# Performance work log

Measured on AMD Instinct MI355X. Metric: run time of the kernel, lower is better.

The kernel has to match this reference:

```python
"""One post-norm DeepNorm hybrid decoder layer with parallel head groups.

The mixing width is split into two head groups that read the same input x:
  group A: causal sliding-window (128) grouped-query attention with learned
           per-head attention sinks, computed in banded 128-query blocks;
  group B: DSA-style sparse attention. A lightweight indexer scores every
           causal key, I[t,s] = sum_h w[t,h] * relu(q_idx[t,h] . k_idx[s]).
           Each query keeps the top min(256, L/4) keys, gathers them and
           attends to them with shared-key/value (MQA) attention.
Each group's output is multiplied by a SiLU gate path of the group's width.
The gated outputs are concatenated and passed through one output projection.
The layer output is LayerNorm(alpha * x + y).

Inputs:
  x          (BATCH, SEQ, D_MODEL) float32
  positions  (BATCH, SEQ) int32
  per-layer parameters, each stacked over DEPTH.
Output:      (BATCH, SEQ, D_MODEL)
"""
import jax, jax.numpy as jnp
from jax import lax
import numpy as np

D_MODEL = 1024
BATCH = 2
SEQ = 8192
DEPTH = 1

HEAD_DIM = 64
D_MIX = D_MODEL
SWA_WIDTH = D_MIX // 2
SWA_Q_HEADS = SWA_WIDTH // HEAD_DIM
SWA_KV_HEADS = 2
SWA_GROUP = SWA_Q_HEADS // SWA_KV_HEADS
DSA_WIDTH = D_MIX - SWA_WIDTH
DSA_Q_HEADS = DSA_WIDTH // HEAD_DIM
IDX_HEADS = 4
IDX_DIM = 64
WINDOW = 128
BLOCK = 128
TOPK_MAX = 256
ROPE_THETA = 10000.0
LN_EPS = 1e-5
ALPHA = (2.0 * DEPTH) ** 0.25
BETA = (8.0 * DEPTH) ** -0.25
COLUMN_SIZES = (
    SWA_Q_HEADS * HEAD_DIM,
    SWA_KV_HEADS * HEAD_DIM,
    SWA_KV_HEADS * HEAD_DIM,
    SWA_WIDTH,
    DSA_Q_HEADS * HEAD_DIM,
    HEAD_DIM,
    HEAD_DIM,
    DSA_WIDTH,
    IDX_HEADS * IDX_DIM,
    IDX_DIM,
    IDX_HEADS,
)
VALUE_COLUMNS = (2, 6)
N_COLS = sum(COLUMN_SIZES)


def rope(x, pos):
    d = x.shape[-1]
    inv = ROPE_THETA ** (-jnp.arange(0, d, 2, dtype=jnp.float32) / d)
    ang = pos.astype(jnp.float32)[:, :, None, None] * inv
    cos, sin = jnp.cos(ang), jnp.sin(ang)
    x1, x2 = jnp.split(x.astype(jnp.float32), 2, axis=-1)
    return jnp.concatenate([x1 * cos - x2 * sin, x2 * cos + x1 * sin], axis=-1).astype(x.dtype)


def layer_norm(x, g, b):
    xf = x.astype(jnp.float32)
    mu = jnp.mean(xf, axis=-1, keepdims=True)
    var = jnp.mean(jnp.square(xf - mu), axis=-1, keepdims=True)
    y = (xf - mu) * lax.rsqrt(var + LN_EPS) * g.astype(jnp.float32) + b.astype(jnp.float32)
    return y.astype(x.dtype)


def sliding_window_sink_attention(q, k, v, sinks):
    b, s, _, d = q.shape
    nb = s // BLOCK
    qb = q.reshape(b, nb, BLOCK, SWA_KV_HEADS, SWA_GROUP, d)

    def with_prev(t):
        t = t.reshape(b, nb, BLOCK, SWA_KV_HEADS, d)
        prev = jnp.pad(t[:, :-1], ((0, 0), (1, 0), (0, 0), (0, 0), (0, 0)))
        return jnp.concatenate([prev, t], axis=2)

    kk, vv = with_prev(k), with_prev(v)
    logits = jnp.einsum('bnqgrd,bnkgd->bngrqk', qb, kk).astype(jnp.float32) * (d ** -0.5)
    blk = jnp.arange(nb)[:, None, None]
    qpos = blk * BLOCK + jnp.arange(BLOCK)[None, :, None]
    kpos = (blk - 1) * BLOCK + jnp.arange(2 * BLOCK)[None, None, :]
    rel = qpos - kpos
    mask = (rel >= 0) & (rel < WINDOW) & (kpos >= 0)
    logits = jnp.where(mask[None, :, None, None], logits, -jnp.inf)
    sink = jnp.broadcast_to(
        sinks.astype(jnp.float32).reshape(SWA_KV_HEADS, SWA_GROUP)[None, None, :, :, None, None],
        logits.shape[:-1] + (1,))
    probs = jax.nn.softmax(jnp.concatenate([logits, sink], axis=-1), axis=-1)[..., :-1]
    out = jnp.einsum('bngrqk,bnkgd->bnqgrd', probs.astype(v.dtype), vv)
    return out.reshape(b, s, SWA_Q_HEADS * d)


def dsa_sparse_attention(q, k, v, q_idx, k_idx, w_idx):
    b, s, h, d = q.shape
    n_sel = min(TOPK_MAX, s // 4)
    nb = s // BLOCK
    key_pos = jnp.arange(s)

    def to_blocks(t):
        return jnp.moveaxis(t.reshape((b, nb, BLOCK) + t.shape[2:]), 1, 0)

    def one_block(args):
        qb, qib, wb, tpos = args
        rel = jax.nn.relu(jnp.einsum('bqhd,bsd->bqhs', qib, k_idx).astype(jnp.float32))
        score = jnp.einsum('bqhs,bqh->bqs', rel, wb.astype(jnp.float32))
        causal = key_pos[None, :] <= tpos[:, None]
        score = jnp.where(causal[None], score, -jnp.inf)
        _, idx = lax.top_k(score, n_sel)
        k_sel = jax.vmap(lambda kk, ii: kk[ii])(k, idx)
        v_sel = jax.vmap(lambda vv, ii: vv[ii])(v, idx)
        logits = jnp.einsum('bqhd,bqkd->bhqk', qb, k_sel).astype(jnp.float32) * (d ** -0.5)
        valid = idx <= tpos[None, :, None]
        logits = jnp.where(valid[:, None], logits, -jnp.inf)
        p = jax.nn.softmax(logits, axis=-1).astype(v.dtype)
        return jnp.einsum('bhqk,bqkd->bqhd', p, v_sel)

    qpos = jnp.arange(s).reshape(nb, BLOCK)
    out = lax.map(one_block, (to_blocks(q), to_blocks(q_idx), to_blocks(w_idx), qpos))
    return jnp.moveaxis(out, 0, 1).reshape(b, s, h * d)


def hybrid_layer(x, positions, w_in, b_in, sinks, w_out, b_out, ln_gain, ln_bias):
    b, s, _ = x.shape
    hcat = jnp.einsum('bsd,dc->bsc', x, w_in) + b_in
    splits = np.cumsum(COLUMN_SIZES)[:-1].tolist()
    aq, ak, av, ag, bq, bk, bv, bg, iq, ik, iw = jnp.split(hcat, splits, axis=-1)
    aq = rope(aq.reshape(b, s, SWA_Q_HEADS, HEAD_DIM), positions)
    ak = rope(ak.reshape(b, s, SWA_KV_HEADS, HEAD_DIM), positions)
    av = av.reshape(b, s, SWA_KV_HEADS, HEAD_DIM)
    a_out = sliding_window_sink_attention(aq, ak, av, sinks) * jax.nn.silu(ag)
    bq = rope(bq.reshape(b, s, DSA_Q_HEADS, HEAD_DIM), positions)
    bk = rope(bk.reshape(b, s, 1, HEAD_DIM), positions)[:, :, 0]
    iq = rope(iq.reshape(b, s, IDX_HEADS, IDX_DIM), positions)
    ik = rope(ik.reshape(b, s, 1, IDX_DIM), positions)[:, :, 0]
    iw = iw * (IDX_HEADS ** -0.5 * IDX_DIM ** -0.5)
    b_mix = dsa_sparse_attention(bq, bk, bv, iq, ik, iw) * jax.nn.silu(bg)
    y = jnp.einsum('bsc,cd->bsd', jnp.concatenate([a_out, b_mix], axis=-1), w_out) + b_out
    return layer_norm(ALPHA * x + y, ln_gain, ln_bias)


def setup_inputs(seed: int = 0) -> dict:
    key = jax.random.key(seed)
    ks = jax.random.split(key, 9)
    x = jax.random.normal(ks[0], (BATCH, SEQ, D_MODEL), jnp.float32)
    positions = jnp.broadcast_to(jnp.arange(SEQ, dtype=jnp.int32), (BATCH, SEQ))
    col_scale = jnp.concatenate([
        jnp.full((n,), BETA if i in VALUE_COLUMNS else 1.0, jnp.float32)
        for i, n in enumerate(COLUMN_SIZES)])
    w_in = jax.random.normal(ks[1], (DEPTH, D_MODEL, N_COLS), jnp.float32) * (D_MODEL ** -0.5) * col_scale
    b_in = 0.02 * jax.random.normal(ks[2], (DEPTH, N_COLS), jnp.float32)
    swa_sinks = jax.random.normal(ks[3], (DEPTH, SWA_Q_HEADS), jnp.float32)
    w_out = jax.random.normal(ks[4], (DEPTH, D_MIX, D_MODEL), jnp.float32) * (D_MIX ** -0.5) * BETA
    b_out = 0.02 * jax.random.normal(ks[5], (DEPTH, D_MODEL), jnp.float32)
    ln_gain = 1.0 + 0.02 * jax.random.normal(ks[6], (DEPTH, D_MODEL), jnp.float32)
    ln_bias = 0.02 * jax.random.normal(ks[7], (DEPTH, D_MODEL), jnp.float32)
    return {"x": x, "positions": positions, "w_in": w_in, "b_in": b_in,
            "swa_sinks": swa_sinks, "w_out": w_out, "b_out": b_out,
            "ln_gain": ln_gain, "ln_bias": ln_bias}


def reference(x, positions, w_in, b_in, swa_sinks, w_out, b_out, ln_gain, ln_bias):
    h = x
    for layer in range(DEPTH):
        h = hybrid_layer(h, positions, w_in[layer], b_in[layer], swa_sinks[layer],
                         w_out[layer], b_out[layer], ln_gain[layer], ln_bias[layer])
    return h
```

## Files before the change

### kernel.hip

```cpp
#include <hip/hip_runtime.h>
#include <hip/hip_cooperative_groups.h>
#include <cstdio>
#include <cstdint>
namespace cg = cooperative_groups;
namespace pg8 {
#define PG8_LAS __attribute__((address_space(3)))
typedef unsigned short bf16_t;
typedef short bf16x8 __attribute__((ext_vector_type(8)));
typedef float f32x4 __attribute__((ext_vector_type(4)));
typedef unsigned u32x4 __attribute__((ext_vector_type(4)));
constexpr int BM = 256, BK = 64, HALF = 128, HTB = HALF * BK * 2  , STAGE_BYTES = 8 * HTB, NXCD = 8, WGM = 8;

__host__ __device__ __forceinline__ int lds_byte(int r, int c) { const int st = (r >> 4) * 2 + (c >> 5), rr = r & 15, cc = c & 31, ob = rr * 64 + cc * 2; return st * 1024 + (ob ^ (((ob >> 9) & 1) << 5)); }
__host__ __device__ __forceinline__ void stage_rc(int b, int& R, int& C) { const int st = b / 1024, sb = b % 1024, swz = sb ^ (((sb >> 9) & 1) << 5); R = (st >> 1) * 16 + swz / 64; C = (st & 1) * 32 + (swz % 64) / 2; }
__host__ __device__ __forceinline__ int perm32(int rho) { const int n = rho >> 4, i = rho & 15; return 8 * (i >> 2) + 4 * n + (i & 3); }

struct Unit { int pm, pn; };
struct Gemm { const bf16_t* A; const bf16_t* Bt; int M, N, K; };

struct StaticOrder {
    int nM, nN, nwg, G, c;
    __host__ __device__ void init(int M, int N, int G_, int c_) { nM = M / BM; nN = N / BM; nwg = nM * nN; G = G_; c = c_; }
    __host__ __device__ bool next(int i, Unit& u) const {
        const long L = (long)i * G + c; if (L >= nwg) return false;
        int wgid = (int)L; { const int q = nwg / NXCD, r = nwg % NXCD, xcd = wgid % NXCD, off = wgid / NXCD; wgid = (xcd < r ? xcd * (q + 1) : r * (q + 1) + (xcd - r) * q) + off; }
        const int nig = WGM * nN, gid = wgid / nig, fm = gid * WGM, gsz = (nM - fm) < WGM ? (nM - fm) : WGM;
        u.pm = fm + ((wgid % nig) % gsz); u.pn = (wgid % nig) / gsz; return true;
    }
    __device__ __forceinline__ void a_ready(const Unit&) const {}
    __device__ __forceinline__ void done(const Unit&) const {}
};

__device__ __forceinline__ unsigned cvt_pk_bf16(float lo, float hi) { unsigned r; asm volatile("v_cvt_pk_bf16_f32 %0, %1, %2" : "=v"(r) : "v"(lo), "v"(hi)); return r; }
template <class Epi, class Sched, bool ALIGN_EPI = false, bool SP2 = false>
__device__ __forceinline__ void gemm_phase(PG8_LAS unsigned char* lds, const Gemm g, const Sched& S, const Epi& E) {
    const int tid = threadIdx.x, wid = __builtin_amdgcn_readfirstlane(tid >> 6), lane = tid & 63, wr = wid >> 2, wc = wid & 3, fr = lane & 15, fq = lane >> 4;
    const int K = g.K, nt = K / BK;
    unsigned voffA[2], voffB[2];
#pragma unroll
    for (int i = 0; i < 2; ++i) { int R, C; stage_rc(tid * 16 + i * 8192, R, C); const int Rb = Epi::PERM ? ((R & ~31) + perm32(R & 31)) : R;
        voffA[i] = (unsigned)(R * K + C) * 2u; voffB[i] = (unsigned)(Rb * K + C) * 2u; }
    const size_t kstep = (size_t)(BK * 2);
    const size_t hstep = (size_t)HALF * K * 2;
    const size_t tstep = 2 * hstep;
    const unsigned ldsw = (unsigned)wid * 1024u;
    const int aoff = lds_byte(wr * 64 + fr, fq * 8), boff = lds_byte(wc * 32 + fr, fq * 8);
#define PG8_SA(b, h) (((b) * 2 + (h)) * HTB)
#define PG8_SB(b, h) ((4 + (b) * 2 + (h)) * HTB)
#define PG8_STAGE(bufoff, gbase, voff) do { _Pragma("unroll") for (int _i = 0; _i < 2; ++_i) \
        __builtin_amdgcn_global_load_lds((const unsigned*)((const char*)(gbase) + (voff)[_i]), (PG8_LAS unsigned*)(lds + (bufoff) + ldsw + _i * 8192), 16, 0, 0); } while (0)
#define PG8_LDA(dst, b, h) do { _Pragma("unroll") for (int m = 0; m < 4; ++m) _Pragma("unroll") for (int k = 0; k < 2; ++k) dst[m][k] = *(const PG8_LAS bf16x8*)(lds + PG8_SA(b, h) + aoff + m * 2048 + k * 1024); } while (0)
#define PG8_LDB(dst, b, h) do { _Pragma("unroll") for (int n = 0; n < 2; ++n) _Pragma("unroll") for (int k = 0; k < 2; ++k) dst[n][k] = *(const PG8_LAS bf16x8*)(lds + PG8_SB(b, h) + boff + n * 2048 + k * 1024); } while (0)
#define PG8_MMA(ai, bj, At, Bt) do { __builtin_amdgcn_s_setprio(1); _Pragma("unroll") for (int m = 0; m < 4; ++m) _Pragma("unroll") for (int n = 0; n < 2; ++n) _Pragma("unroll") for (int k = 0; k < 2; ++k) \
        acc[ai][bj][m][n] = __builtin_amdgcn_mfma_f32_16x16x32_bf16(Bt[n][k], At[m][k], acc[ai][bj][m][n], 0, 0, 0); __builtin_amdgcn_s_setprio(0); } while (0)
#define PG8_WAIT_V(n) asm volatile("s_waitcnt vmcnt(" #n ")" ::: "memory")
#define PG8_WAIT_L(n) asm volatile("s_waitcnt lgkmcnt(" #n ")" ::: "memory")
#define PG8_BAR __builtin_amdgcn_s_barrier()
#define PG8_SCHED __builtin_amdgcn_sched_barrier(0)
    Unit cur, nxt; int ui = 0;
    if (!S.next(0, cur)) return;
    f32x4 acc[2][2][4][2];
#pragma unroll
    for (int a = 0; a < 2; ++a)
#pragma unroll
        for (int b = 0; b < 2; ++b)
#pragma unroll
            for (int m = 0; m < 4; ++m)
#pragma unroll
                for (int n = 0; n < 2; ++n) acc[a][b][m][n] = (f32x4){0.f, 0.f, 0.f, 0.f};
    bf16x8 At[4][2], B0[2][2], B1[2][2];
    const char* cA = (const char*)g.A + (size_t)cur.pm * tstep; const char* cB = (const char*)g.Bt + (size_t)cur.pn * tstep;
    S.a_ready(cur);
    if constexpr (SP2) {
        PG8_STAGE(PG8_SB(0, 0), cB, voffB); PG8_STAGE(PG8_SB(0, 1), cB + hstep, voffB); PG8_STAGE(PG8_SA(0, 0), cA, voffA); PG8_STAGE(PG8_SA(0, 1), cA + hstep, voffA);
        if (wr == 1) PG8_BAR;
        PG8_WAIT_V(2); PG8_BAR;
        PG8_STAGE(PG8_SB(1, 0), cB + kstep, voffB); PG8_STAGE(PG8_SA(1, 0), cA + kstep, voffA); PG8_STAGE(PG8_SB(1, 1), cB + hstep + kstep, voffB);
        PG8_WAIT_V(6); PG8_BAR;
    } else {
        PG8_STAGE(PG8_SB(0, 0), cB, voffB); PG8_STAGE(PG8_SA(0, 0), cA, voffA); PG8_STAGE(PG8_SB(0, 1), cB + hstep, voffB); PG8_STAGE(PG8_SA(0, 1), cA + hstep, voffA);
        if (wr == 1) PG8_BAR;
        PG8_WAIT_V(4); PG8_BAR;
        PG8_STAGE(PG8_SB(1, 0), cB + kstep, voffB); PG8_STAGE(PG8_SA(1, 0), cA + kstep, voffA); PG8_STAGE(PG8_SB(1, 1), cB + hstep + kstep, voffB);
        PG8_WAIT_V(6); PG8_BAR;
    }
    for (;;) {
        const bool has_next = S.next(ui + 1, nxt);
        const char* nA = has_next ? (const char*)g.A + (size_t)nxt.pm * tstep : cA; const char* nB = has_next ? (const char*)g.Bt + (size_t)nxt.pn * tstep : cB;
        for (int t = 0; t < nt; t += 2) {
            const bool last = (t == nt - 2);
            const char* a1 = cA + (size_t)(t + 1) * kstep;
            const char* a2 = last ? nA : cA + (size_t)(t + 2) * kstep; const char* b2 = last ? nB : cB + (size_t)(t + 2) * kstep;
            const char* a3 = a2 + kstep; const char* b3 = b2 + kstep;
            if (last && has_next) S.a_ready(nxt);
            if constexpr (SP2) {
            PG8_LDB(B0, 0, 0); PG8_LDB(B1, 0, 1); PG8_SCHED; PG8_LDA(At, 0, 0); PG8_STAGE(PG8_SA(1, 1), a1 + hstep, voffA);
            PG8_WAIT_V(8); PG8_WAIT_L(0); PG8_BAR; PG8_MMA(0, 0, At, B0); PG8_MMA(0, 1, At, B1); PG8_BAR; PG8_SCHED;
            PG8_LDA(At, 0, 1); PG8_STAGE(PG8_SB(0, 0), b2, voffB); PG8_STAGE(PG8_SB(0, 1), b2 + hstep, voffB); PG8_STAGE(PG8_SA(0, 0), a2, voffA);
            PG8_WAIT_V(8); PG8_WAIT_L(0); PG8_BAR; PG8_MMA(1, 0, At, B0); PG8_MMA(1, 1, At, B1); PG8_BAR; PG8_SCHED;
            PG8_LDB(B0, 1, 0); PG8_LDB(B1, 1, 1); PG8_SCHED; PG8_LDA(At, 1, 0); PG8_STAGE(PG8_SA(0, 1), a2 + hstep, voffA);
            PG8_WAIT_V(8); PG8_WAIT_L(0); PG8_BAR; PG8_MMA(0, 0, At, B0); PG8_MMA(0, 1, At, B1); PG8_BAR; PG8_SCHED;
            PG8_LDA(At, 1, 1); PG8_STAGE(PG8_SB(1, 0), b3, voffB); PG8_STAGE(PG8_SB(1, 1), b3 + hstep, voffB); PG8_STAGE(PG8_SA(1, 0), a3, voffA);
            PG8_WAIT_V(8); PG8_WAIT_L(0); PG8_BAR; PG8_MMA(1, 0, At, B0); PG8_MMA(1, 1, At, B1); PG8_BAR; PG8_SCHED;
            } else {
            PG8_LDB(B0, 0, 0); PG8_SCHED; PG8_LDA(At, 0, 0); PG8_STAGE(PG8_SA(1, 1), a1 + hstep, voffA);
            PG8_WAIT_L(8); PG8_BAR; PG8_WAIT_L(0); PG8_MMA(0, 0, At, B0); PG8_BAR; PG8_SCHED;
            PG8_LDB(B1, 0, 1); PG8_STAGE(PG8_SB(0, 0), b2, voffB);
            PG8_BAR; PG8_WAIT_L(0); PG8_MMA(0, 1, At, B1); PG8_BAR;
            PG8_LDA(At, 0, 1); PG8_STAGE(PG8_SA(0, 0), a2, voffA);
            PG8_BAR; PG8_WAIT_L(0); PG8_MMA(1, 0, At, B0); PG8_BAR; PG8_SCHED;
            PG8_STAGE(PG8_SB(0, 1), b2 + hstep, voffB);
            PG8_WAIT_V(6); PG8_BAR; PG8_MMA(1, 1, At, B1); PG8_BAR;
            PG8_LDB(B0, 1, 0); PG8_SCHED; PG8_LDA(At, 1, 0); PG8_STAGE(PG8_SA(0, 1), a2 + hstep, voffA);
            PG8_WAIT_L(8); PG8_BAR; PG8_WAIT_L(0); PG8_MMA(0, 0, At, B0); PG8_BAR; PG8_SCHED;
            PG8_LDB(B1, 1, 1); PG8_STAGE(PG8_SB(1, 0), b3, voffB);
            PG8_BAR; PG8_WAIT_L(0); PG8_MMA(0, 1, At, B1); PG8_BAR;
            PG8_LDA(At, 1, 1); PG8_STAGE(PG8_SA(1, 0), a3, voffA);
            PG8_BAR; PG8_WAIT_L(0); PG8_MMA(1, 0, At, B0); PG8_BAR; PG8_SCHED;
            PG8_STAGE(PG8_SB(1, 1), b3 + hstep, voffB);
            PG8_WAIT_V(6); PG8_BAR; PG8_MMA(1, 1, At, B1); PG8_BAR;
            }
        }
        if constexpr (ALIGN_EPI) { if (wr == 0) PG8_BAR; }
        if constexpr (!Epi::AFTER_DRAIN) { E(acc, cur, wr, wc, fr, fq); S.done(cur); }
        if (!has_next) break;
#pragma unroll
        for (int a = 0; a < 2; ++a)
#pragma unroll
            for (int b = 0; b < 2; ++b)
#pragma unroll
                for (int m = 0; m < 4; ++m)
#pragma unroll
                    for (int n = 0; n < 2; ++n) acc[a][b][m][n] = (f32x4){0.f, 0.f, 0.f, 0.f};
        cur = nxt; cA = nA; cB = nB; ++ui;
        if constexpr (ALIGN_EPI) { if (wr == 1) PG8_BAR; }
    }
    PG8_WAIT_V(0);
    if constexpr (!ALIGN_EPI) { if (wr == 0) PG8_BAR; }
    PG8_BAR;
    if constexpr (Epi::AFTER_DRAIN) { E.fused(acc, cur, wr, wc, fr, fq, lds, wid, lane); S.done(cur); }
#undef PG8_SA
#undef PG8_SB
#undef PG8_STAGE
#undef PG8_LDA
#undef PG8_LDB
#undef PG8_MMA
#undef PG8_WAIT_V
#undef PG8_WAIT_L
#undef PG8_BAR
#undef PG8_SCHED
}
}
#define LAS __attribute__((address_space(3)))
typedef unsigned short bf16_t;
typedef short bf16x8 __attribute__((ext_vector_type(8)));
typedef short s16x4 __attribute__((ext_vector_type(4)));
typedef float f32x4 __attribute__((ext_vector_type(4)));
typedef float f32x2 __attribute__((ext_vector_type(2)));
typedef float f32x16 __attribute__((ext_vector_type(16)));
typedef unsigned u32x4 __attribute__((ext_vector_type(4)));
typedef unsigned u32x2 __attribute__((ext_vector_type(2)));
using pg8::cvt_pk_bf16;

constexpr int SEQ = 8192, NB = 2, M = NB * SEQ, DM = 1024, NCOL = 2756, NPAD = 2816, HP = 2752;
constexpr int C_AQ = 0, C_AK = 512, C_AV = 640, C_AG = 768, C_BQ = 1280, C_BK = 1792, C_BV = 1856, C_BG = 1920, C_IQ = 2432, C_IK = 2688, C_IW = 2752;
constexpr float LOG2E = 1.4426950408889634f, QSCALE = 0.125f * LOG2E, LN_EPS = 1e-5f;
constexpr float ALPHA = 1.189207115002721f;
constexpr size_t MiB = 1u << 20;
constexpr size_t WS_CTL = 0, WS_BTIN = 2 * MiB, WS_BTOUT = 8 * MiB, WS_CS = 10 * MiB, WS_IW = 14 * MiB, WS_NSEL = 15 * MiB, WS_SEL = 16 * MiB,
                 WS_XN = 24 * MiB, WS_H = 56 * MiB, WS_MIX = 142 * MiB, WS_YPRE = 174 * MiB, WS_END = 238 * MiB;
constexpr int LDS_BYTES = 147456;
constexpr int NTHREADS = 512, NWAVES = 8;
#define MFMA32(a, b, c) __builtin_amdgcn_mfma_f32_32x32x16_bf16((a), (b), (c), 0, 0, 0)
#define LDSWAIT() asm volatile("s_waitcnt lgkmcnt(0)" ::: "memory")

__device__ __forceinline__ int crow(int i, int h) { return (i & 3) + 8 * (i >> 2) + 4 * h; }
__device__ __forceinline__ int swap45(int c) { return (c & ~48) | ((c & 16) << 1) | ((c & 32) >> 1); }
__device__ __forceinline__ float bf2f(unsigned short b) { return __uint_as_float((unsigned)b << 16); }
__device__ __forceinline__ bf16x8 ldg16(const bf16_t* p) { return *(const bf16x8*)p; }
__device__ __forceinline__ bf16x8 pack8(const f32x16& x, int s) {
  u32x4 p; p.x = cvt_pk_bf16(x[8 * s + 0], x[8 * s + 1]); p.y = cvt_pk_bf16(x[8 * s + 2], x[8 * s + 3]); p.z = cvt_pk_bf16(x[8 * s + 4], x[8 * s + 5]); p.w = cvt_pk_bf16(x[8 * s + 6], x[8 * s + 7]);
  return __builtin_bit_cast(bf16x8, p);
}
__device__ __forceinline__ float relu1(float x) { return __builtin_amdgcn_fmed3f(x, 0.f, __builtin_inff()); }
__device__ __forceinline__ s16x4 tr_read(LAS unsigned char* p) { return __builtin_amdgcn_ds_read_tr16_b64_v4i16((LAS s16x4*)p); }

struct Args { const float* x; const int* pos; const float* w_in; const float* b_in; const float* sinks; const float* w_out; const float* b_out; const float* ln_g; const float* ln_b;
              float* out; unsigned char* ws; };

__device__ __forceinline__ void p0_transpose_item(const float* W, int N, bf16_t* WT, bool perm, LAS float* scr, int item, int nblk, int lane) {
  const int kb = item / nblk, nb = item % nblk, k0 = 64 * kb, n0 = 32 * nb;
  const int nn = n0 + (lane & 31);
#pragma unroll 8
  for (int i = 0; i < 32; ++i) { const int kk = 2 * i + (lane >> 5); scr[kk * 33 + (lane & 31)] = nn < N ? W[(size_t)(k0 + kk) * N + nn] : 0.f; }
  LDSWAIT();
  const int c = lane & 7;
#pragma unroll
  for (int j = 0; j < 4; ++j) { const int n = (lane >> 3) + 8 * j; const LAS float* s = scr + (8 * c) * 33 + n;
    u32x4 o; o.x = cvt_pk_bf16(s[0 * 33], s[1 * 33]); o.y = cvt_pk_bf16(s[2 * 33], s[3 * 33]); o.z = cvt_pk_bf16(s[4 * 33], s[5 * 33]); o.w = cvt_pk_bf16(s[6 * 33], s[7 * 33]);
    const int grow = perm ? swap45(n0 + n) : (n0 + n);
    *(u32x4*)(WT + (size_t)grow * 1024 + k0 + 8 * c) = o; }
  LDSWAIT();
}
__device__ __forceinline__ void p0_prologue(const Args& a, LAS unsigned char* lds) {
  const int tid = threadIdx.x, lane = tid & 63, wid = tid >> 6;
  const int gw = blockIdx.x * NWAVES + wid, NGW = gridDim.x * NWAVES;
  LAS float* scr = (LAS float*)(lds + wid * 16384);
  bf16_t* BTIN = (bf16_t*)(a.ws + WS_BTIN); bf16_t* BTOUT = (bf16_t*)(a.ws + WS_BTOUT);
  constexpr int NBI = NPAD / 32, I_IN = 16 * NBI, I_OUT = 16 * 32;
  for (int it = gw; it < I_IN + I_OUT; it += NGW) {
    if (it < I_IN) p0_transpose_item(a.w_in, NCOL, BTIN, true, scr, it, NBI, lane);
    else p0_transpose_item(a.w_out, DM, BTOUT, false, scr, it - I_IN, 32, lane);
  }
  const int gt = blockIdx.x * NTHREADS + tid, NGT = gridDim.x * NTHREADS;
  bf16_t* XN = (bf16_t*)(a.ws + WS_XN);
  for (int i = gt; i < M * DM / 8; i += NGT) {
    const f32x4 v0 = *(const f32x4*)(a.x + (size_t)i * 8), v1 = *(const f32x4*)(a.x + (size_t)i * 8 + 4);
    u32x4 o; o.x = cvt_pk_bf16(v0[0], v0[1]); o.y = cvt_pk_bf16(v0[2], v0[3]); o.z = cvt_pk_bf16(v1[0], v1[1]); o.w = cvt_pk_bf16(v1[2], v1[3]);
    *(u32x4*)(XN + (size_t)i * 8) = o;
  }
  f32x2* CS = (f32x2*)(a.ws + WS_CS);
  for (int i = gt; i < M * 32; i += NGT) {
    const int row = i >> 5, j = i & 31;
    const float inv = exp2f(-(float)j * (13.287712379549449f / 32.0f));
    const float ang = (float)a.pos[row] * inv;
    CS[i] = (f32x2){cosf(ang), sinf(ang)};
  }
}

struct EpiInProj {
  static constexpr bool PERM = false, AFTER_DRAIN = false;
  bf16_t* H; float* IW; const float* bias; const f32x2* CS;
  __device__ __forceinline__ void operator()(const f32x4 (&acc)[2][2][4][2], const pg8::Unit& u, int wr, int wc, int fr, int fq) const {
    const int row0 = u.pm * 256 + wr * 64 + fr;
    const int dloc = 16 * (wc & 1) + 4 * fq;
#pragma unroll
    for (int bj = 0; bj < 2; ++bj) {
      const int G = 4 * u.pn + 2 * bj + (wc >> 1);
      if (G >= 44) continue;
      const int col1 = 64 * G + dloc;
      if (G == 43) {
        if (dloc == 0) {
          const f32x4 b1 = *(const f32x4*)(bias + col1);
#pragma unroll
          for (int ai = 0; ai < 2; ++ai)
#pragma unroll
            for (int m = 0; m < 4; ++m) { const int row = row0 + 128 * ai + 16 * m; *(f32x4*)(IW + (size_t)row * 4) = (acc[ai][bj][m][0] + b1) * 0.0625f; }
        }
        continue;
      }
      const f32x4 b1 = *(const f32x4*)(bias + col1), b2 = *(const f32x4*)(bias + col1 + 32);
      const bool rope = (G < 10) || (G >= 20 && G < 29) || (G >= 38);
      const bool silu = (G >= 12 && G < 20) || (G >= 30 && G < 38);
      const float sc = ((G < 8) || (G >= 20 && G < 28)) ? QSCALE : 1.0f;
#pragma unroll
      for (int ai = 0; ai < 2; ++ai)
#pragma unroll
        for (int m = 0; m < 4; ++m) {
          const int row = row0 + 128 * ai + 16 * m;
          f32x4 v1 = acc[ai][bj][m][0] + b1, v2 = acc[ai][bj][m][1] + b2;
          if (rope) {
            const f32x4 cs0 = *(const f32x4*)((const float*)CS + ((size_t)row * 32 + dloc) * 2), cs1 = *(const f32x4*)((const float*)CS + ((size_t)row * 32 + dloc) * 2 + 4);
            const f32x4 c = {cs0[0], cs0[2], cs1[0], cs1[2]}, s = {cs0[1], cs0[3], cs1[1], cs1[3]};
            const f32x4 o1 = v1 * c - v2 * s, o2 = v2 * c + v1 * s;
            v1 = o1 * sc; v2 = o2 * sc;
          } else if (silu) {
#pragma unroll
            for (int i = 0; i < 4; ++i) { v1[i] = v1[i] / (1.0f + __expf(-v1[i])); v2[i] = v2[i] / (1.0f + __expf(-v2[i])); }
          }
          u32x2 w1, w2; w1.x = cvt_pk_bf16(v1[0], v1[1]); w1.y = cvt_pk_bf16(v1[2], v1[3]); w2.x = cvt_pk_bf16(v2[0], v2[1]); w2.y = cvt_pk_bf16(v2[2], v2[3]);
          bf16_t* p = H + (size_t)row * HP + col1;
          *(u32x2*)p = w1; *(u32x2*)(p + 32) = w2;
        }
    }
  }
};
struct EpiOutProj {
  static constexpr bool PERM = false, AFTER_DRAIN = false;
  float* Y; const float* bias; const float* x;
  __device__ __forceinline__ void operator()(const f32x4 (&acc)[2][2][4][2], const pg8::Unit& u, int wr, int wc, int fr, int fq) const {
    const int row0 = u.pm * 256 + wr * 64 + fr, col0 = u.pn * 256 + wc * 32 + 4 * fq;
#pragma unroll
    for (int bj = 0; bj < 2; ++bj)
#pragma unroll
      for (int n = 0; n < 2; ++n) { const int col = col0 + 128 * bj + 16 * n; const f32x4 bv = *(const f32x4*)(bias + col);
#pragma unroll
        for (int ai = 0; ai < 2; ++ai)
#pragma unroll
          for (int m = 0; m < 4; ++m) { const size_t off = (size_t)(row0 + 128 * ai + 16 * m) * DM + col;
            *(f32x4*)(Y + off) = acc[ai][bj][m][n] + bv + ALPHA * *(const f32x4*)(x + off); } }
  }
};
__device__ __forceinline__ void swa_unit(LAS unsigned char* lds, int u, const bf16_t* H, const float* sinks, bf16_t* MIX) {
  const int tid = threadIdx.x, lane = tid & 63, wid = __builtin_amdgcn_readfirstlane(tid >> 6), r = lane & 31, h = lane >> 5;
  const int g = u & 1, qb = (u >> 1) & 127, b = u >> 8;
  const size_t rowbase = (size_t)b * SEQ;
  const int t00 = qb * 64, kbase = t00 - 128;
  for (int i = tid; i < 192 * 8; i += NTHREADS) {
    const int kl = i >> 3, piece = i & 7, key = kbase + kl;
    u32x4 v = {0u, 0u, 0u, 0u};
    if (key >= 0) v = *(const u32x4*)(H + (rowbase + key) * HP + C_AV + g * 64 + piece * 8);
    *(LAS u32x4*)(lds + kl * 128 + piece * 16) = v;
  }
  __syncthreads();
  const int r4 = wid & 3, sub = wid >> 2, hq = g * 4 + r4, t0 = t00 + 32 * sub;
  bf16x8 Bq[4];
#pragma unroll
  for (int ks = 0; ks < 4; ++ks) Bq[ks] = ldg16(H + (rowbase + t0 + r) * HP + C_AQ + hq * 64 + 16 * ks + 8 * h);
  f32x16 S[5];
#pragma unroll
  for (int tl = 0; tl < 5; ++tl) {
    const int key = t0 - 128 + 32 * tl + r, kc = key < 0 ? 0 : key;
    f32x16 acc;
#pragma unroll
    for (int i = 0; i < 16; ++i) acc[i] = 0.f;
#pragma unroll
    for (int ks = 0; ks < 4; ++ks) { const bf16x8 A = ldg16(H + (rowbase + kc) * HP + C_AK + g * 64 + 16 * ks + 8 * h); acc = MFMA32(A, Bq[ks], acc); }
    S[tl] = acc;
  }
  const float sk = sinks[hq] * LOG2E;
  float mx = sk;
#pragma unroll
  for (int tl = 0; tl < 5; ++tl)
#pragma unroll
    for (int i = 0; i < 16; ++i) {
      const int rel = r + 128 - 32 * tl - crow(i, h), key = t0 + r - rel;
      const bool valid = rel >= 0 && rel < 128 && key >= 0;
      S[tl][i] = valid ? S[tl][i] : -INFINITY;
      mx = fmaxf(mx, S[tl][i]);
    }
  mx = fmaxf(mx, __shfl_xor(mx, 32));
  float sum = 0.f;
#pragma unroll
  for (int tl = 0; tl < 5; ++tl)
#pragma unroll
    for (int i = 0; i < 16; ++i) { const float p = exp2f(S[tl][i] - mx); S[tl][i] = p; sum += p; }
  sum += __shfl_xor(sum, 32);
  sum += exp2f(sk - mx);
  const float rs = 1.0f / sum;
  f32x16 O[2];
#pragma unroll
  for (int dt = 0; dt < 2; ++dt)
#pragma unroll
    for (int i = 0; i < 16; ++i) O[dt][i] = 0.f;
  const int i16 = lane & 15, q4 = i16 >> 2, p4 = i16 & 3, g16 = (lane >> 4) & 1;
  LAS unsigned char* vb = lds + (32 * sub + 4 * h + q4) * 128 + (16 * g16 + 4 * p4) * 2;
#pragma unroll
  for (int tl = 0; tl < 5; ++tl)
#pragma unroll
    for (int s = 0; s < 2; ++s) {
      const bf16x8 P = pack8(S[tl], s);
#pragma unroll
      for (int dt = 0; dt < 2; ++dt) {
        LAS unsigned char* p = vb + (32 * tl + 16 * s) * 128 + dt * 64;
        const s16x4 lo = tr_read(p), hi = tr_read(p + 8 * 128);
        const bf16x8 A2 = __builtin_shufflevector(lo, hi, 0, 1, 2, 3, 4, 5, 6, 7);
        O[dt] = MFMA32(A2, P, O[dt]);
      }
    }
  const size_t row = rowbase + t0 + r;
#pragma unroll
  for (int dt = 0; dt < 2; ++dt)
#pragma unroll
    for (int g4 = 0; g4 < 4; ++g4) {
      const int d = 32 * dt + 8 * g4 + 4 * h;
      const u32x2 gt = *(const u32x2*)(H + row * HP + C_AG + hq * 64 + d);
      const float o0 = O[dt][4 * g4 + 0] * rs * __uint_as_float(gt.x << 16), o1 = O[dt][4 * g4 + 1] * rs * __uint_as_float(gt.x & 0xffff0000u);
      const float o2 = O[dt][4 * g4 + 2] * rs * __uint_as_float(gt.y << 16), o3 = O[dt][4 * g4 + 3] * rs * __uint_as_float(gt.y & 0xffff0000u);
      u32x2 w; w.x = cvt_pk_bf16(o0, o1); w.y = cvt_pk_bf16(o2, o3);
      *(u32x2*)(MIX + row * DM + hq * 64 + d) = w;
    }
  __syncthreads();
}

constexpr int LC = 768, L_SCR = 98304, L_HIST = 135168, L_CNT = 143360, L_TAU = 143488, L_WL = 143616, L_UNIT = 144128, L_BAR = 144256;
__device__ __forceinline__ void radix_pass2(LAS unsigned* L, unsigned n, LAS unsigned* hist, int shift_hi, unsigned& prefix, unsigned& mask, unsigned& kk, unsigned& kept, int lane) {
#pragma unroll 1
  for (int p = 0; p < 2; ++p) {
    const int shift = shift_hi - 8 * p;
    *(LAS u32x4*)(hist + 4 * lane) = (u32x4){0u, 0u, 0u, 0u};
    LDSWAIT();
    for (unsigned i = 4u * lane; i < n; i += 256u) {
      const u32x4 e4 = *(LAS u32x4*)(L + i);
#pragma unroll
      for (int j = 0; j < 4; ++j) { const unsigned e = e4[j]; if (i + j < n && (e & mask) == prefix) __hip_atomic_fetch_add(hist + ((e >> shift) & 255u), 1u, __ATOMIC_RELAXED, __HIP_MEMORY_SCOPE_WORKGROUP); }
    }
    LDSWAIT();
    const u32x4 hb = *(LAS u32x4*)(hist + 4 * lane);
    const unsigned s4 = hb.x + hb.y + hb.z + hb.w;
    unsigned incl = s4;
#pragma unroll
    for (int o = 1; o < 64; o <<= 1) { const unsigned t = __shfl_down(incl, o); if (lane + o < 64) incl += t; }
    unsigned run = incl - s4;
    bool found = false; unsigned Bl = 0u, abl = 0u, bcl = 0u;
#pragma unroll
    for (int bb = 3; bb >= 0; --bb) { const unsigned c = hb[bb]; if (!found && run < kk && run + c >= kk) { found = true; Bl = 4u * lane + bb; abl = run; bcl = c; } run += c; }
    const unsigned long long fm = __ballot(found);
    const int src = __ffsll((long long)fm) - 1;
    const unsigned B = __shfl(Bl, src), above = __shfl(abl, src), bc = __shfl(bcl, src);
    prefix |= B << shift; mask |= 255u << shift;
    kept = (256u - kk) + above + bc;
    kk -= above;
  }
}
__device__ __forceinline__ unsigned compact_ge(LAS unsigned* L, unsigned n, unsigned prefix, int lane) {
  unsigned off = 0u;
  for (unsigned base = 0; base < n; base += 64) {
    const unsigned i = base + lane; const unsigned e = (i < n) ? L[i] : 0u; const bool keep = (i < n) && (e >= prefix);
    const unsigned long long km = __ballot(keep);
    const unsigned pos = off + (unsigned)__popcll(km & ((1ull << lane) - 1ull));
    if (keep) L[pos] = e;
    off += (unsigned)__popcll(km);
  }
  LDSWAIT();
  return off;
}
__device__ __forceinline__ void select_compact(LAS unsigned* L, unsigned n, LAS unsigned* hist, unsigned limit, LAS unsigned* cntp, LAS float* taup, int lane) {
  unsigned prefix = 0u, mask = 0u, kk = 256u, kept = n;
  radix_pass2(L, n, hist, 24, prefix, mask, kk, kept, lane);
  unsigned n1 = compact_ge(L, n, prefix, lane);
  if (n1 > limit) {
    radix_pass2(L, n1, hist, 8, prefix, mask, kk, kept, lane);
    n1 = compact_ge(L, n1, prefix, lane);
  }
  if (lane == 0) {
    const unsigned p19 = prefix & 0xffffe000u;
    const unsigned fb = (p19 & 0x80000000u) ? (p19 ^ 0x80000000u) : ~p19;
    *cntp = n1; *taup = p19 ? __uint_as_float(fb) : -INFINITY;
  }
  LDSWAIT();
}

__device__ __forceinline__ void indexer_unit(LAS unsigned char* lds, int u, const bf16_t* H, const float* IW, unsigned short* SEL, int* NSEL) {
  const int tid = threadIdx.x, lane = tid & 63, wid = __builtin_amdgcn_readfirstlane(tid >> 6), r = lane & 31, h = lane >> 5;
  const int b = u & 1, qblk = 255 - (u >> 1);
  LAS unsigned* lists = (LAS unsigned*)lds;
  LAS float* scr = (LAS float*)(lds + L_SCR + wid * 4608);
  LAS unsigned* hist = (LAS unsigned*)(lds + L_HIST + wid * 1024);
  LAS unsigned* cnt = (LAS unsigned*)(lds + L_CNT);
  LAS float* tau = (LAS float*)(lds + L_TAU);
  LAS float* wl = (LAS float*)(lds + L_WL);
  const int q0 = qblk * 32; const size_t rowbase = (size_t)b * SEQ;
  if (tid < 32) { cnt[tid] = 0u; tau[tid] = -INFINITY; *(LAS f32x4*)(wl + tid * 4) = *(const f32x4*)(IW + (rowbase + q0 + tid) * 4); }
  bf16x8 Aq[4][4];
#pragma unroll
  for (int rt = 0; rt < 4; ++rt)
#pragma unroll
    for (int ks = 0; ks < 4; ++ks) Aq[rt][ks] = ldg16(H + (rowbase + q0 + 8 * rt + (r >> 2)) * HP + C_IQ + (r & 3) * 64 + 16 * ks + 8 * h);
  __syncthreads();
  const int nch = (q0 + 32 + 255) >> 8;
  float mytau = -INFINITY; const int myq = lane & 31, mykh = lane >> 5;
  bf16x8 Bk[4];
#pragma unroll
  for (int ks = 0; ks < 4; ++ks) Bk[ks] = ldg16(H + (rowbase + wid * 32 + r) * HP + C_IK + 16 * ks + 8 * h);
  for (int c = 0; c < nch; ++c) {
    const int kt0 = c * 256 + wid * 32;
    bf16x8 Bn[4];
#pragma unroll
    for (int ks = 0; ks < 4; ++ks) Bn[ks] = Bk[ks];
    if (c + 1 < nch) {
#pragma unroll
      for (int ks = 0; ks < 4; ++ks) Bn[ks] = ldg16(H + (rowbase + kt0 + 256 + r) * HP + C_IK + 16 * ks + 8 * h);
    }
    if (kt0 <= q0 + 31) {
#pragma unroll
      for (int rt = 0; rt < 4; ++rt) {
        f32x16 acc;
#pragma unroll
        for (int i = 0; i < 16; ++i) acc[i] = 0.f;
#pragma unroll
        for (int ks = 0; ks < 4; ++ks) acc = MFMA32(Aq[rt][ks], Bk[ks], acc);
#pragma unroll
        for (int g = 0; g < 4; ++g) {
          const int ql = 8 * rt + 2 * g + h;
          const f32x4 w = *(LAS f32x4*)(wl + ql * 4);
          float s = w[0] * relu1(acc[4 * g]);
          s = __builtin_fmaf(w[1], relu1(acc[4 * g + 1]), s); s = __builtin_fmaf(w[2], relu1(acc[4 * g + 2]), s); s = __builtin_fmaf(w[3], relu1(acc[4 * g + 3]), s);
          scr[ql * 36 + r] = s;
        }
      }
      LDSWAIT();
      f32x4 e[4];
#pragma unroll
      for (int i = 0; i < 4; ++i) e[i] = *(LAS f32x4*)(scr + myq * 36 + mykh * 16 + 4 * i);
      unsigned m = 0u;
#pragma unroll
      for (int i = 0; i < 4; ++i)
#pragma unroll
        for (int j = 0; j < 4; ++j) asm volatile("v_cmp_ge_f32 vcc, %1, %2\n\tv_addc_co_u32 %0, vcc, %0, %0, vcc" : "+v"(m) : "v"(e[i][j]), "v"(mytau) : "vcc");
      int nv = q0 + myq - (kt0 + 16 * mykh) + 1; nv = nv < 0 ? 0 : (nv > 16 ? 16 : nv);
      m &= (0xffffu << (16 - nv)) & 0xffffu;
      const unsigned np = (unsigned)__popc(m);
      unsigned pos = 0u;
      if (np) pos = __hip_atomic_fetch_add(cnt + myq, np, __ATOMIC_RELAXED, __HIP_MEMORY_SCOPE_WORKGROUP);
      LAS unsigned* lp = lists + myq * LC;
      while (m) {
        const int bb = 31 - __clz((int)m); m ^= 1u << bb;
        const int j = 15 - bb;
        const float sv = scr[myq * 36 + mykh * 16 + j];
        unsigned ub = __float_as_uint(sv); ub = (ub & 0x7fffffffu) ? ub : 0u;
        const unsigned ord = ub ^ ((unsigned)((int)ub >> 31) | 0x80000000u);
        lp[pos] = (ord & 0xffffe000u) | (unsigned)(8191 - (kt0 + 16 * mykh + j)); ++pos;
      }
    }
    __syncthreads();
    const bool last = (c == nch - 1);
    for (int qq = wid; qq < 32; qq += 8) {
      const unsigned n = cnt[qq];
      if (last ? (n > 256u) : (n > (unsigned)(LC - 256))) select_compact(lists + qq * LC, n, hist, last ? 256u : 384u, cnt + qq, tau + qq, lane);
    }
    __syncthreads();
    mytau = tau[myq];
#pragma unroll
    for (int ks = 0; ks < 4; ++ks) Bk[ks] = Bn[ks];
  }
  for (int qq = wid; qq < 32; qq += 8) {
    const unsigned n = cnt[qq]; const size_t row = rowbase + q0 + qq;
#pragma unroll
    for (int i = 0; i < 4; ++i) { const int sl = lane + 64 * i; SEL[row * 256 + sl] = (unsigned)sl < n ? (unsigned short)(8191u - (lists[qq * LC + sl] & 0x1fffu)) : (unsigned short)0; }
    if (lane == 0) NSEL[row] = (int)n;
  }
  __syncthreads();
}

__device__ __forceinline__ void sparse_attn_phase(LAS unsigned char* lds, const bf16_t* H, const unsigned short* SEL, const int* NSEL, bf16_t* MIX) {
  const int tid = threadIdx.x, lane = tid & 63, wid = __builtin_amdgcn_readfirstlane(tid >> 6), r = lane & 31, h = lane >> 5;
  const int gw = blockIdx.x * NWAVES + wid, NGW = gridDim.x * NWAVES;
  LAS unsigned char* vbuf = lds + wid * 8192;
  LAS unsigned char* selb = lds + 65536 + wid * 512;
  const int i16 = lane & 15, q4 = i16 >> 2, p4 = i16 & 3, g16 = (lane >> 4) & 1;
  const unsigned troff = (4 * h + q4) * 128 + (16 * g16 + 4 * p4) * 2;
  const bf16_t* Hk = H + C_BK + 8 * h;
  const bf16_t* Hv = H + C_BV + (lane & 7) * 8;
#define SP_LOAD(A, V, tl) do { \
    const int kidx_ = (int)*(LAS unsigned short*)(selb + 2 * (32 * (tl) + r)); \
    _Pragma("unroll") for (int ks = 0; ks < 4; ++ks) A[ks] = ldg16(Hk + (rowbase + kidx_) * HP + 16 * ks); \
    _Pragma("unroll") for (int i = 0; i < 4; ++i) { const int kiv_ = (int)*(LAS unsigned short*)(selb + 2 * (32 * (tl) + (lane >> 3) + 8 * i)); \
      V[i] = *(const u32x4*)(Hv + (rowbase + kiv_) * HP); } } while (0)
#define SP_COMPUTE(A, V, tl) do { \
    LAS unsigned char* vb = vbuf + ((tl) & 1) * 4096; \
    f32x16 S; \
    _Pragma("unroll") for (int i = 0; i < 16; ++i) S[i] = 0.f; \
    _Pragma("unroll") for (int ks = 0; ks < 4; ++ks) S = MFMA32(A[ks], Bq[ks], S); \
    _Pragma("unroll") for (int i = 0; i < 4; ++i) *(LAS u32x4*)(vb + ((lane >> 3) + 8 * i) * 128 + (lane & 7) * 16) = V[i]; \
    float tm = -INFINITY; \
    _Pragma("unroll") for (int i = 0; i < 16; ++i) { const bool valid = 32 * (tl) + crow(i, h) < n; S[i] = valid ? S[i] : -INFINITY; tm = fmaxf(tm, S[i]); } \
    tm = fmaxf(tm, __shfl_xor(tm, 32)); \
    const float mn = fmaxf(mx, tm), corr = exp2f(mx - mn); \
    mx = mn; \
    float ps = 0.f; \
    _Pragma("unroll") for (int i = 0; i < 16; ++i) { const float p = exp2f(S[i] - mn); S[i] = p; ps += p; } \
    sum = sum * corr + ps; \
    _Pragma("unroll") for (int dt = 0; dt < 2; ++dt) _Pragma("unroll") for (int i = 0; i < 16; ++i) O[dt][i] *= corr; \
    LDSWAIT(); \
    _Pragma("unroll") for (int s = 0; s < 2; ++s) { \
      const bf16x8 P = pack8(S, s); \
      _Pragma("unroll") for (int dt = 0; dt < 2; ++dt) { \
        LAS unsigned char* p = vb + troff + (16 * s) * 128 + dt * 64; \
        const s16x4 lo = tr_read(p), hi = tr_read(p + 8 * 128); \
        const bf16x8 A2 = __builtin_shufflevector(lo, hi, 0, 1, 2, 3, 4, 5, 6, 7); \
        O[dt] = MFMA32(A2, P, O[dt]); } } } while (0)
  for (int row = gw; row < M; row += NGW) {
    const size_t rowbase = (size_t)(row >> 13) * SEQ;
    const int n = __builtin_amdgcn_readfirstlane(NSEL[row]);
    const int nt = (n + 31) >> 5;
    *(LAS u32x2*)(selb + lane * 8) = *(const u32x2*)(SEL + (size_t)row * 256 + lane * 4);
    bf16x8 Bq[4];
#pragma unroll
    for (int ks = 0; ks < 4; ++ks) { bf16x8 v = ldg16(H + (size_t)row * HP + C_BQ + (r & 7) * 64 + 16 * ks + 8 * h); if (r >= 8) v = (bf16x8){0, 0, 0, 0, 0, 0, 0, 0}; Bq[ks] = v; }
    f32x16 O[2];
#pragma unroll
    for (int dt = 0; dt < 2; ++dt)
#pragma unroll
      for (int i = 0; i < 16; ++i) O[dt][i] = 0.f;
    float mx = -INFINITY, sum = 0.f;
    LDSWAIT();
    bf16x8 A0[4], A1[4]; u32x4 V0[4], V1[4];
    SP_LOAD(A0, V0, 0);
    for (int tl = 0; tl < nt; tl += 2) {
      if (tl + 1 < nt) SP_LOAD(A1, V1, tl + 1);
      SP_COMPUTE(A0, V0, tl);
      if (tl + 1 < nt) {
        if (tl + 2 < nt) SP_LOAD(A0, V0, tl + 2);
        SP_COMPUTE(A1, V1, tl + 1);
      }
    }
    sum += __shfl_xor(sum, 32);
    const float rs = 1.0f / sum;
    if (r < 8) {
#pragma unroll
      for (int dt = 0; dt < 2; ++dt)
#pragma unroll
        for (int g4 = 0; g4 < 4; ++g4) {
          const int d = 32 * dt + 8 * g4 + 4 * h;
          const u32x2 gt = *(const u32x2*)(H + (size_t)row * HP + C_BG + r * 64 + d);
          const float o0 = O[dt][4 * g4 + 0] * rs * __uint_as_float(gt.x << 16), o1 = O[dt][4 * g4 + 1] * rs * __uint_as_float(gt.x & 0xffff0000u);
          const float o2 = O[dt][4 * g4 + 2] * rs * __uint_as_float(gt.y << 16), o3 = O[dt][4 * g4 + 3] * rs * __uint_as_float(gt.y & 0xffff0000u);
          u32x2 w; w.x = cvt_pk_bf16(o0, o1); w.y = cvt_pk_bf16(o2, o3);
          *(u32x2*)(MIX + (size_t)row * DM + 512 + r * 64 + d) = w;
        }
    }
    LDSWAIT();
  }
#undef SP_LOAD
#undef SP_COMPUTE
}

__device__ __forceinline__ float wave_sum(float v) {
#pragma unroll
  for (int o = 1; o < 64; o <<= 1) v += __shfl_xor(v, o);
  return v;
}
__device__ __forceinline__ void ln_phase(const float* Y, const float* g, const float* bta, float* out) {
  const int tid = threadIdx.x, lane = tid & 63, wid = tid >> 6;
  const int gw = blockIdx.x * NWAVES + wid, NGW = gridDim.x * NWAVES;
  f32x4 gv[4], bv[4];
#pragma unroll
  for (int j = 0; j < 4; ++j) { gv[j] = *(const f32x4*)(g + 4 * lane + 256 * j); bv[j] = *(const f32x4*)(bta + 4 * lane + 256 * j); }
  for (int row = gw; row < M; row += NGW) {
    const f32x4* yr = (const f32x4*)(Y + (size_t)row * DM) + lane;
    f32x4 v[4]; float s = 0.f;
#pragma unroll
    for (int j = 0; j < 4; ++j) { v[j] = yr[64 * j]; s += (v[j][0] + v[j][1]) + (v[j][2] + v[j][3]); }
    const float mean = wave_sum(s) * (1.f / DM); float s2 = 0.f;
#pragma unroll
    for (int j = 0; j < 4; ++j) { v[j] = v[j] - mean; s2 += (v[j][0] * v[j][0] + v[j][1] * v[j][1]) + (v[j][2] * v[j][2] + v[j][3] * v[j][3]); }
    const float rstd = 1.f / sqrtf(wave_sum(s2) * (1.f / DM) + LN_EPS);
    f32x4* o = (f32x4*)(out + (size_t)row * DM) + lane;
#pragma unroll
    for (int j = 0; j < 4; ++j) o[64 * j] = v[j] * rstd * gv[j] + bv[j];
  }
}

#define XB_TMO      128
#define XB_XCNT(j)  (256  + 64 * (j))
#define XB_XSUB(j)  (1280 + 64 * (j))
#define XB_XGEN(j)  (2304 + 64 * (j))
#define XB_TOP      3328
#define XB_TOPGEN   3392
#define XCD_BAR_WORDS 3456
#define XB_SPIN_CAP (1u << 18)

__device__ __forceinline__ unsigned xb_ld(unsigned* p)              { return __hip_atomic_load(p, __ATOMIC_RELAXED, __HIP_MEMORY_SCOPE_AGENT); }
__device__ __forceinline__ unsigned xb_add(unsigned* p, unsigned v) { return __hip_atomic_fetch_add(p, v, __ATOMIC_RELAXED, __HIP_MEMORY_SCOPE_AGENT); }
__device__ __forceinline__ unsigned xb_xcc_id() { return (unsigned)__builtin_amdgcn_s_getreg((3 << 11) | 20) & 0xFu; }
#define XB_SPIN(cond, bar) do { unsigned _sp = 0; while (cond) { __builtin_amdgcn_s_sleep(1); \
    if ((++_sp & 255u) == 0u) { if (xb_ld(&(bar)[XB_TMO])) break; if (_sp > XB_SPIN_CAP) { atomicAdd(&(bar)[XB_TMO], 1u); break; } } } } while (0)

struct XcdBarrier {
    unsigned* bar; unsigned x;
    volatile LAS unsigned* st;
};

__device__ __forceinline__ XcdBarrier xcd_barrier_post(unsigned* bar, volatile LAS unsigned* st) {
    XcdBarrier b; b.bar = bar; b.x = xb_xcc_id(); b.st = st;
    if (threadIdx.x == 0) (void)xb_add(&bar[XB_XCNT(b.x)], 1u);
    return b;
}
__device__ __forceinline__ void xcd_barrier_complete(unsigned* bar, unsigned x, unsigned& nloc, unsigned& nx) {
    const unsigned G = gridDim.x * gridDim.y * gridDim.z;
    unsigned sum, cnt, mine, sp = 0u;
    for (;;) {
        sum = 0u; cnt = 0u; mine = 0u;
#pragma unroll
        for (unsigned j = 0; j < 16; ++j) { const unsigned c = xb_ld(&bar[XB_XCNT(j)]); sum += c; cnt += (c > 0u) ? 1u : 0u; mine = (j == x) ? c : mine; }
        if (sum == G) break;
        __builtin_amdgcn_s_sleep(1);
        if ((++sp & 255u) == 0u) { if (xb_ld(&bar[XB_TMO])) break; if (sp > XB_SPIN_CAP) { atomicAdd(&bar[XB_TMO], 1u); break; } }
// ... 121 lines not shown
```

Before: 766.7 us.

## Overlap next-chunk indexer scoring with top-k selection and enlarge candidate lists

Indexer scores for the next key chunk are now computed right after the per-query selection/compaction step, before the barrier, so MFMA scoring overlaps with select_compact work in other waves. The candidate-list capacity grows from 768 to 960 entries, which triggers compaction less often, and the radix histogram now shares the per-wave score scratch region. LDS use rises, and cross-lane shuffles are replaced with readlane. The risks are larger LDS per block and the histogram overwriting scratch scores that are still needed, which depends on the ordering with the barrier.

```diff
diff --git a/kernel.hip b/kernel.hip
--- a/kernel.hip
+++ b/kernel.hip
@@ -169,7 +169,7 @@
 constexpr size_t MiB = 1u << 20;
 constexpr size_t WS_CTL = 0, WS_BTIN = 2 * MiB, WS_BTOUT = 8 * MiB, WS_CS = 10 * MiB, WS_IW = 14 * MiB, WS_NSEL = 15 * MiB, WS_SEL = 16 * MiB,
                  WS_XN = 24 * MiB, WS_H = 56 * MiB, WS_MIX = 142 * MiB, WS_YPRE = 174 * MiB, WS_END = 238 * MiB;
-constexpr int LDS_BYTES = 147456;
+constexpr int LDS_BYTES = 160768;
 constexpr int NTHREADS = 512, NWAVES = 8;
 #define MFMA32(a, b, c) __builtin_amdgcn_mfma_f32_32x32x16_bf16((a), (b), (c), 0, 0, 0)
 #define LDSWAIT() asm volatile("s_waitcnt lgkmcnt(0)" ::: "memory")
@@ -373,7 +373,8 @@
   __syncthreads();
 }
 
-constexpr int LC = 768, L_SCR = 98304, L_HIST = 135168, L_CNT = 143360, L_TAU = 143488, L_WL = 143616, L_UNIT = 144128, L_BAR = 144256;
+constexpr int LC = 960, L_SCR = 32 * LC * 4, L_CNT = L_SCR + 8 * 4608, L_TAU = L_CNT + 128, L_WL = L_TAU + 128, L_UNIT = L_WL + 512, L_BAR = L_UNIT + 64;
+static_assert(L_BAR + 64 <= LDS_BYTES, "LDS map");
 __device__ __forceinline__ void radix_pass2(LAS unsigned* L, unsigned n, LAS unsigned* hist, int shift_hi, unsigned& prefix, unsigned& mask, unsigned& kk, unsigned& kept, int lane) {
 #pragma unroll 1
   for (int p = 0; p < 2; ++p) {
@@ -397,7 +398,7 @@
     for (int bb = 3; bb >= 0; --bb) { const unsigned c = hb[bb]; if (!found && run < kk && run + c >= kk) { found = true; Bl = 4u * lane + bb; abl = run; bcl = c; } run += c; }
     const unsigned long long fm = __ballot(found);
     const int src = __ffsll((long long)fm) - 1;
-    const unsigned B = __shfl(Bl, src), above = __shfl(abl, src), bc = __shfl(bcl, src);
+    const unsigned B = (unsigned)__builtin_amdgcn_readlane((int)Bl, src), above = (unsigned)__builtin_amdgcn_readlane((int)abl, src), bc = (unsigned)__builtin_amdgcn_readlane((int)bcl, src);
     prefix |= B << shift; mask |= 255u << shift;
     kept = (256u - kk) + above + bc;
     kk -= above;
@@ -436,7 +437,7 @@
   const int b = u & 1, qblk = 255 - (u >> 1);
   LAS unsigned* lists = (LAS unsigned*)lds;
   LAS float* scr = (LAS float*)(lds + L_SCR + wid * 4608);
-  LAS unsigned* hist = (LAS unsigned*)(lds + L_HIST + wid * 1024);
+  LAS unsigned* hist = (LAS unsigned*)(lds + L_SCR + wid * 4608);
   LAS unsigned* cnt = (LAS unsigned*)(lds + L_CNT);
   LAS float* tau = (LAS float*)(lds + L_TAU);
   LAS float* wl = (LAS float*)(lds + L_WL);
@@ -453,32 +454,26 @@
   bf16x8 Bk[4];
 #pragma unroll
   for (int ks = 0; ks < 4; ++ks) Bk[ks] = ldg16(H + (rowbase + wid * 32 + r) * HP + C_IK + 16 * ks + 8 * h);
+#define IDX_SCORE(c_) do { const int kt0_ = (c_) * 256 + wid * 32; \
+    if (kt0_ <= q0 + 31) { \
+      _Pragma("unroll") for (int rt = 0; rt < 4; ++rt) { \
+        f32x16 acc; \
+        _Pragma("unroll") for (int i = 0; i < 16; ++i) acc[i] = 0.f; \
+        _Pragma("unroll") for (int ks = 0; ks < 4; ++ks) acc = MFMA32(Aq[rt][ks], Bk[ks], acc); \
+        _Pragma("unroll") for (int g = 0; g < 4; ++g) { \
+          const int ql = 8 * rt + 2 * g + h; \
+          const f32x4 w = *(LAS f32x4*)(wl + ql * 4); \
+          float s = w[0] * relu1(acc[4 * g]); \
+          s = __builtin_fmaf(w[1], relu1(acc[4 * g + 1]), s); s = __builtin_fmaf(w[2], relu1(acc[4 * g + 2]), s); s = __builtin_fmaf(w[3], relu1(acc[4 * g + 3]), s); \
+          scr[ql * 36 + r] = s; } } } } while (0)
+  IDX_SCORE(0);
   for (int c = 0; c < nch; ++c) {
     const int kt0 = c * 256 + wid * 32;
-    bf16x8 Bn[4];
-#pragma unroll
-    for (int ks = 0; ks < 4; ++ks) Bn[ks] = Bk[ks];
     if (c + 1 < nch) {
 #pragma unroll
-      for (int ks = 0; ks < 4; ++ks) Bn[ks] = ldg16(H + (rowbase + kt0 + 256 + r) * HP + C_IK + 16 * ks + 8 * h);
+      for (int ks = 0; ks < 4; ++ks) Bk[ks] = ldg16(H + (rowbase + kt0 + 256 + r) * HP + C_IK + 16 * ks + 8 * h);
     }
     if (kt0 <= q0 + 31) {
-#pragma unroll
-      for (int rt = 0; rt < 4; ++rt) {
-        f32x16 acc;
-#pragma unroll
-        for (int i = 0; i < 16; ++i) acc[i] = 0.f;
-#pragma unroll
-        for (int ks = 0; ks < 4; ++ks) acc = MFMA32(Aq[rt][ks], Bk[ks], acc);
-#pragma unroll
-        for (int g = 0; g < 4; ++g) {
-          const int ql = 8 * rt + 2 * g + h;
-          const f32x4 w = *(LAS f32x4*)(wl + ql * 4);
-          float s = w[0] * relu1(acc[4 * g]);
-          s = __builtin_fmaf(w[1], relu1(acc[4 * g + 1]), s); s = __builtin_fmaf(w[2], relu1(acc[4 * g + 2]), s); s = __builtin_fmaf(w[3], relu1(acc[4 * g + 3]), s);
-          scr[ql * 36 + r] = s;
-        }
-      }
       LDSWAIT();
       f32x4 e[4];
 #pragma unroll
@@ -509,11 +504,11 @@
       const unsigned n = cnt[qq];
       if (last ? (n > 256u) : (n > (unsigned)(LC - 256))) select_compact(lists + qq * LC, n, hist, last ? 256u : 384u, cnt + qq, tau + qq, lane);
     }
+    if (!last) IDX_SCORE(c + 1);
     __syncthreads();
     mytau = tau[myq];
-#pragma unroll
-    for (int ks = 0; ks < 4; ++ks) Bk[ks] = Bn[ks];
-  }
+  }
+#undef IDX_SCORE
   for (int qq = wid; qq < 32; qq += 8) {
     const unsigned n = cnt[qq]; const size_t row = rowbase + q0 + qq;
 #pragma unroll
```

After: 723.2 us. 1.06x faster.
